# Optimization experiments

Measured on AMD Instinct MI355X. Metric: run time of the kernel, lower is better.

The kernel has to match this reference:

```python
"""One layer of a hybrid diffusion / flow-matching backbone over latent tokens.

Two parallel token-mixer branches read the same adaLN-modulated, RMS-normalised input:
  A) FNet-style Fourier mixing: real part of the 2-D DFT over (positions, group channels), 4 channel groups.
  B) 2-D neighbourhood attention (NATTEN style) over the latent grid: a clamped min(8, ROWS) x 16 window of
     latent keys plus ALL context keys in one softmax; learned per-head 2-D relative position bias, QK-norm,
     2-D axial rotary on latent queries / keys.
Each branch carries a SiLU gate path (Mamba-block widening), is projected to D_MODEL, and the branches are merged
by per-channel sigmoid gates computed from the input (Griffin-style), followed by one output projection.
Context tokens form an un-noised prefix of the same trunk (same weights, modulated by c_ctx) and only read context.

Inputs:  x (BATCH, SEQ, D_MODEL), c (BATCH, D_MODEL), ctx (BATCH, CTX_LEN, D_MODEL), c_ctx (D_MODEL,), per-layer weights.
Output:  latent stream (BATCH, SEQ, D_MODEL).
"""
import jax, jax.numpy as jnp
from jax import lax

D_MODEL = 2048
BATCH = 8
SEQ = 2048
DEPTH = 1

GRID_W = 64
CTX_LEN = 256
N_HEADS = 16
HEAD_DIM = D_MODEL // N_HEADS
ATTN_WIDTH = N_HEADS * HEAD_DIM
F_GROUPS = 4
F_GROUP_DIM = D_MODEL // 8
F_WIDTH = F_GROUPS * F_GROUP_DIM
MAX_WIN_R = 8
WIN_C = 16
ROT_PER_AXIS = HEAD_DIM // 2
ROPE_BASE = 10000.0
EPS = 1e-6

OFF_ZF = F_WIDTH
OFF_Q = 2 * F_WIDTH
OFF_K = OFF_Q + ATTN_WIDTH
OFF_V = OFF_K + ATTN_WIDTH
OFF_ZA = OFF_V + ATTN_WIDTH
OFF_GF = OFF_ZA + ATTN_WIDTH
OFF_GA = OFF_GF + D_MODEL
IN_WIDTH = OFF_GA + D_MODEL
SPLIT_POINTS = (OFF_ZF, OFF_Q, OFF_K, OFF_V, OFF_ZA, OFF_GF, OFF_GA)


def _rms(x):
    xf = x.astype(jnp.float32)
    return (xf * lax.rsqrt(jnp.mean(xf * xf, axis=-1, keepdims=True) + EPS)).astype(x.dtype)


def _qk_norm(x, gain):
    return _rms(x) * gain.astype(x.dtype)


def _heads(t):
    B, N, _ = t.shape
    return t.reshape(B, N, N_HEADS, HEAD_DIM).transpose(0, 2, 1, 3)


def _merge_heads(t):
    B, H, N, Dh = t.shape
    return t.transpose(0, 2, 1, 3).reshape(B, N, H * Dh)


def _axial_rope(n_tok):
    t = jnp.arange(n_tok)
    pos = jnp.stack([t // GRID_W, t % GRID_W], axis=-1).astype(jnp.float32)
    n_freq = ROT_PER_AXIS // 2
    inv_freq = ROPE_BASE ** (-jnp.arange(n_freq, dtype=jnp.float32) / n_freq)
    ang = pos[..., None] * inv_freq
    return jnp.cos(ang), jnp.sin(ang)


def _apply_rope(x, cos, sin):
    B, H, N, Dh = x.shape
    xr = x.reshape(B, H, N, 2, 2, ROT_PER_AXIS // 2)
    x0, x1 = xr[..., 0, :], xr[..., 1, :]
    cos = cos.astype(x.dtype)
    sin = sin.astype(x.dtype)
    out = jnp.stack([x0 * cos - x1 * sin, x1 * cos + x0 * sin], axis=-2)
    return out.reshape(B, H, N, Dh)


def _fourier_mix(u):
    B, N, _ = u.shape
    ug = u.reshape(B, N, F_GROUPS, F_GROUP_DIM).astype(jnp.float32)
    y = jnp.fft.fft2(ug, axes=(1, 3), norm="ortho").real
    return y.reshape(B, N, F_WIDTH).astype(u.dtype)


def _merge_branches(u_f, z_f, o, z_a, g_f, g_a, w_f_out, w_a_out, w_out):
    y_f = (_fourier_mix(u_f) * jax.nn.silu(z_f)) @ w_f_out
    y_a = (o * jax.nn.silu(z_a)) @ w_a_out
    y = jax.nn.sigmoid(g_f) * y_f + jax.nn.sigmoid(g_a) * y_a
    return y @ w_out


def _neighbourhood_attention(q, k, v, k_ctx, v_ctx, rpb):
    B, H, S, Dh = q.shape
    rows = S // GRID_W
    win_r = min(MAX_WIN_R, rows)
    scale = HEAD_DIM ** -0.5
    qg = q.reshape(B, H, rows, GRID_W, Dh)
    kg = k.reshape(B, H, rows, GRID_W, Dh)
    vg = v.reshape(B, H, rows, GRID_W, Dh)
    cols = jnp.arange(GRID_W)
    col_start = jnp.clip(cols - WIN_C // 2, 0, GRID_W - WIN_C)
    col_idx = col_start[:, None] + jnp.arange(WIN_C)[None, :]
    dc_idx = col_idx - cols[:, None] + (WIN_C - 1)

    def one_row(r):
        r_start = jnp.clip(r - win_r // 2, 0, rows - win_r)
        q_r = lax.dynamic_index_in_dim(qg, r, axis=2, keepdims=False)
        k_band = lax.dynamic_slice_in_dim(kg, r_start, win_r, axis=2)
        v_band = lax.dynamic_slice_in_dim(vg, r_start, win_r, axis=2)
        k_nb = k_band[:, :, :, col_idx, :]
        v_nb = v_band[:, :, :, col_idx, :]
        dr_idx = r_start + jnp.arange(win_r) - r + (MAX_WIN_R - 1)
        bias = rpb[:, dr_idx[:, None, None], dc_idx[None, :, :]]
        bias = bias.transpose(0, 2, 1, 3).reshape(H, GRID_W, win_r * WIN_C).astype(jnp.float32)
        s_loc = jnp.einsum('bhqd,bhiqjd->bhqij', q_r, k_nb).reshape(B, H, GRID_W, win_r * WIN_C)
        s_ctx = jnp.einsum('bhqd,bhld->bhql', q_r, k_ctx)
        logits = jnp.concatenate([s_loc.astype(jnp.float32) * scale + bias,
                                  s_ctx.astype(jnp.float32) * scale], axis=-1)
        p = jax.nn.softmax(logits, axis=-1).astype(v.dtype)
        n_loc = win_r * WIN_C
        p_loc = p[..., :n_loc].reshape(B, H, GRID_W, win_r, WIN_C)
        p_ctx = p[..., n_loc:]
        return (jnp.einsum('bhqij,bhiqjd->bhqd', p_loc, v_nb)
                + jnp.einsum('bhql,bhld->bhqd', p_ctx, v_ctx))

    out = lax.map(one_row, jnp.arange(rows))
    return out.transpose(1, 2, 0, 3, 4).reshape(B, H, S, Dh)


def _latent_mixer(h, k_ctx, v_ctx, w_in, q_gain, k_gain, rpb, w_f_out, w_a_out, w_out):
    S = h.shape[1]
    u_f, z_f, q, k, v, z_a, g_f, g_a = jnp.split(h @ w_in, SPLIT_POINTS, axis=-1)
    cos, sin = _axial_rope(S)
    q = _apply_rope(_qk_norm(_heads(q), q_gain), cos, sin)
    k = _apply_rope(_qk_norm(_heads(k), k_gain), cos, sin)
    o = _merge_heads(_neighbourhood_attention(q, k, _heads(v), k_ctx, v_ctx, rpb))
    return _merge_branches(u_f, z_f, o, z_a, g_f, g_a, w_f_out, w_a_out, w_out)


def _context_kv(h_ctx, w_in, k_gain):
    k, v = jnp.split(h_ctx @ w_in[:, OFF_K:OFF_ZA], [ATTN_WIDTH], axis=-1)
    return _qk_norm(_heads(k), k_gain), _heads(v)


def _context_mixer(h_ctx, w_in, q_gain, k_gain, w_f_out, w_a_out, w_out):
    u_f, z_f, q, k, v, z_a, g_f, g_a = jnp.split(h_ctx @ w_in, SPLIT_POINTS, axis=-1)
    q = _qk_norm(_heads(q), q_gain)
    k = _qk_norm(_heads(k), k_gain)
    v = _heads(v)
    logits = jnp.einsum('bhqd,bhkd->bhqk', q, k).astype(jnp.float32) * (HEAD_DIM ** -0.5)
    p = jax.nn.softmax(logits, axis=-1).astype(v.dtype)
    o = _merge_heads(jnp.einsum('bhqk,bhkd->bhqd', p, v))
    return _merge_branches(u_f, z_f, o, z_a, g_f, g_a, w_f_out, w_a_out, w_out), k, v


def setup_inputs(seed: int = 0) -> dict:
    key = jax.random.key(seed)
    ks = jax.random.split(key, 14)
    f32 = jnp.float32
    nrm = lambda k, shape, s: jax.random.normal(k, shape, f32) * s
    return {
        "x": nrm(ks[0], (BATCH, SEQ, D_MODEL), 1.0),
        "c": nrm(ks[1], (BATCH, D_MODEL), 1.0),
        "ctx": nrm(ks[2], (BATCH, CTX_LEN, D_MODEL), 1.0),
        "c_ctx": nrm(ks[3], (D_MODEL,), 1.0),
        "w_mod": nrm(ks[4], (DEPTH, D_MODEL, 3 * D_MODEL), D_MODEL ** -0.5),
        "b_mod": nrm(ks[5], (DEPTH, 3 * D_MODEL), 0.02),
        "w_in": nrm(ks[6], (DEPTH, D_MODEL, IN_WIDTH), D_MODEL ** -0.5),
        "q_gain": 1.0 + nrm(ks[7], (DEPTH, HEAD_DIM), 0.02),
        "k_gain": 1.0 + nrm(ks[8], (DEPTH, HEAD_DIM), 0.02),
        "rpb": nrm(ks[9], (DEPTH, N_HEADS, 2 * MAX_WIN_R - 1, 2 * WIN_C - 1), 0.1),
        "w_f_out": nrm(ks[10], (DEPTH, F_WIDTH, D_MODEL), F_WIDTH ** -0.5),
        "w_a_out": nrm(ks[11], (DEPTH, ATTN_WIDTH, D_MODEL), ATTN_WIDTH ** -0.5),
        "w_out": nrm(ks[12], (DEPTH, D_MODEL, D_MODEL), D_MODEL ** -0.5),
    }


def reference(x, c, ctx, c_ctx, w_mod, b_mod, w_in, q_gain, k_gain, rpb, w_f_out, w_a_out, w_out):
    silu_c = jax.nn.silu(c)
    silu_cc = jax.nn.silu(c_ctx)
    for l in range(DEPTH):
        mod_x = silu_c @ w_mod[l] + b_mod[l]
        mod_c = silu_cc @ w_mod[l] + b_mod[l]
        shift_x, scale_x, gate_x = jnp.split(mod_x[:, None, :], 3, axis=-1)
        shift_c, scale_c, gate_c = jnp.split(mod_c, 3, axis=-1)
        h_ctx = _rms(ctx) * (1.0 + scale_c) + shift_c
        h_x = _rms(x) * (1.0 + scale_x) + shift_x
        if l < DEPTH - 1:
            y_ctx, k_ctx, v_ctx = _context_mixer(h_ctx, w_in[l], q_gain[l], k_gain[l],
                                                 w_f_out[l], w_a_out[l], w_out[l])
            ctx_next = ctx + gate_c * y_ctx
        else:
            k_ctx, v_ctx = _context_kv(h_ctx, w_in[l], k_gain[l])
            ctx_next = ctx
        y_x = _latent_mixer(h_x, k_ctx, v_ctx, w_in[l], q_gain[l], k_gain[l], rpb[l],
                            w_f_out[l], w_a_out[l], w_out[l])
        x = x + gate_x * y_x
        ctx = ctx_next
    return x
```

## Files before the change

kernel.hip:

```cpp
#include <hip/hip_runtime.h>
#include <stdint.h>
#include <string.h>
#include <stdio.h>

typedef unsigned short bf16_t;
typedef short bf16x8 __attribute__((ext_vector_type(8)));
typedef float f32x4 __attribute__((ext_vector_type(4)));
typedef unsigned u32x4 __attribute__((ext_vector_type(4)));
typedef unsigned u32x2 __attribute__((ext_vector_type(2)));

constexpr int D = 2048, NB = 8, S = 2048, L = 256, NH = 16, HD = 128, FW = 1024, INW = 14336;
constexpr int OFF_ZF = 1024, OFF_Q = 2048, OFF_K = 4096, OFF_V = 6144, OFF_ZA = 8192, OFF_GF = 10240, OFF_GA = 12288;
constexpr size_t MiB = 1u << 20;
constexpr float QSCALE = 0.08838834764831845f * 1.4426950408889634f;
constexpr size_t WS_UZ = 0, WS_Q = 64 * MiB, WS_K = 128 * MiB, WS_V = 192 * MiB, WS_SZA = 256 * MiB, WS_SGF = 320 * MiB, WS_SGA = 384 * MiB,
                 WS_KC = 448 * MiB, WS_VC = 456 * MiB, WS_WFA = 464 * MiB, WS_WO = 476 * MiB, WS_DFTA = 484 * MiB,
                 WS_CTL = 500 * MiB, WS_MOD = 501 * MiB, WS_ROPE = 502 * MiB, WS_CS = 503 * MiB, WS_MODP = 504 * MiB, WS_END = 512 * MiB;
constexpr size_t DO_H = 0, DO_HC = 64 * MiB, DO_WIN = 72 * MiB, DO_PQT = 0;

__device__ __forceinline__ unsigned f2bf(float f) { unsigned u = __float_as_uint(f); return (u + 0x7fffu + ((u >> 16) & 1u)) >> 16; }
__device__ __forceinline__ float bf2f(unsigned h) { return __uint_as_float(h << 16); }
__device__ __forceinline__ float silu_f(float z) { return z / (1.0f + expf(-z)); }
__device__ __forceinline__ float sigm_f(float z) { return 1.0f / (1.0f + expf(-z)); }
__device__ __forceinline__ float wave_sum(float v) {
// ... 39 lines not shown
__device__ __forceinline__ void xcd_barrier_complete(unsigned* bar, unsigned x, unsigned& nloc, unsigned& nx) {
    const unsigned G = gridDim.x * gridDim.y * gridDim.z;
    unsigned sum, cnt, mine, sp = 0u;
    for (;;) {
        sum = 0u; cnt = 0u; mine = 0u;
#pragma unroll
        for (unsigned j = 0; j < 16; ++j) { const unsigned c = xb_ld(&bar[XB_XCNT(j)]); sum += c; cnt += (c > 0u) ? 1u : 0u; mine = (j == x) ? c : mine; }
        if (sum == G) break;
        __builtin_amdgcn_s_sleep(1);
        if ((++sp & 255u) == 0u) { if (xb_ld(&bar[XB_TMO])) break; if (sp > XB_SPIN_CAP) { atomicAdd(&bar[XB_TMO], 1u); break; } }
    }
    nloc = mine > 0u ? mine : 1u; nx = cnt > 0u ? cnt : 1u;
}
__device__ __forceinline__ void xcd_barrier(const XcdBarrier& b) {
    asm volatile("s_waitcnt vmcnt(0)" ::: "memory");
    __syncthreads();
    if (threadIdx.x == 0) {
        unsigned* bar = b.bar;
        __builtin_amdgcn_s_waitcnt(0);
        unsigned nloc = b.st[0], nx = b.st[1];
        if (nloc == 0u) { xcd_barrier_complete(bar, b.x, nloc, nx); b.st[0] = nloc; b.st[1] = nx; }
        const unsigned old = xb_add(&bar[XB_XSUB(b.x)], 1u);
        const unsigned gen = old / nloc;
        if (old + 1u == (gen + 1u) * nloc) {
            __builtin_amdgcn_fence(__ATOMIC_RELEASE, "agent");
            asm volatile("s_waitcnt vmcnt(0)" ::: "memory");
            const unsigned og = xb_add(&bar[XB_TOP], 1u);
            const unsigned tg = og / nx;
            if (og + 1u == (tg + 1u) * nx) xb_add(&bar[XB_TOPGEN], 1u);
            else XB_SPIN(xb_ld(&bar[XB_TOPGEN]) == tg, bar);
            __builtin_amdgcn_fence(__ATOMIC_ACQUIRE, "agent");
            xb_add(&bar[XB_XGEN(b.x)], 1u);
            asm volatile("s_waitcnt vmcnt(0)" ::: "memory");
        } else {
            XB_SPIN(xb_ld(&bar[XB_XGEN(b.x)]) == gen, bar);
            __builtin_amdgcn_fence(__ATOMIC_ACQUIRE, "agent");
            asm volatile("s_waitcnt vmcnt(0)" ::: "memory");
        }
    }
    __syncthreads();
}

namespace pg8 {
constexpr int BM = 256, BK = 64, HALF = 128, HTB = HALF * BK * 2, STAGE_BYTES = 8 * HTB;
__host__ __device__ __forceinline__ int lds_byte(int r, int c) { const int st = (r >> 4) * 2 + (c >> 5), rr = r & 15, cc = c & 31, ob = rr * 64 + cc * 2; return st * 1024 + (ob ^ (((ob >> 9) & 1) << 5)); }
__host__ __device__ __forceinline__ void stage_rc(int b, int& R, int& C) { const int st = b / 1024, sb = b % 1024, swz = sb ^ (((sb >> 9) & 1) << 5); R = (st >> 1) * 16 + swz / 64; C = (st & 1) * 32 + (swz % 64) / 2; }
__host__ __device__ __forceinline__ int perm32(int rho) { const int n = rho >> 4, i = rho & 15; return 8 * (i >> 2) + 4 * n + (i & 3); }
struct Unit { int pm, pn, x0, x1, nt, keep; long aoff, boff; };
struct Gemm { const bf16_t* A; const bf16_t* Bt; int lda, ldb; };
__device__ __forceinline__ unsigned cvt_pk_bf16(float lo, float hi) { unsigned r; asm volatile("v_cvt_pk_bf16_f32 %0, %1, %2" : "=v"(r) : "v"(lo), "v"(hi)); return r; }

template <class Epi, class Sched>
__device__ __forceinline__ void gemm_phase(LAS unsigned char* lds, const Gemm g, const Sched& S, const Epi& E) {
    const int tid = threadIdx.x, wid = __builtin_amdgcn_readfirstlane(tid >> 6), lane = tid & 63, wr = wid >> 2, wc = wid & 3, fr = lane & 15, fq = lane >> 4;
    unsigned voffA[2], voffB[2];
#pragma unroll
    for (int i = 0; i < 2; ++i) { int R, C; stage_rc(tid * 16 + i * 8192, R, C); const int Rb = 64 * (R >> 5) + perm32(R & 31);
        voffA[i] = (unsigned)(R * g.lda + C) * 2u; voffB[i] = (unsigned)(Rb * g.ldb + C) * 2u; }
    const size_t kstep = (size_t)(BK * 2);
    const size_t hstepA = (size_t)HALF * g.lda * 2, hstepB = (size_t)32 * g.ldb * 2;
    const unsigned ldsw = (unsigned)wid * 1024u;
    const int aoff = lds_byte(wr * 64 + fr, fq * 8), boff = lds_byte(wc * 32 + fr, fq * 8);
#define PG8_SA(b, h) (((b) * 2 + (h)) * HTB)
#define PG8_SB(b, h) ((4 + (b) * 2 + (h)) * HTB)
#define PG8_STAGE(bufoff, gbase, voff) do { _Pragma("unroll") for (int _i = 0; _i < 2; ++_i) \
        __builtin_amdgcn_global_load_lds((const unsigned*)((const char*)(gbase) + (voff)[_i]), (LAS unsigned*)(lds + (bufoff) + ldsw + _i * 8192), 16, 0, 0); } while (0)
#define PG8_LDA(dst, b, h) do { _Pragma("unroll") for (int m = 0; m < 4; ++m) _Pragma("unroll") for (int k = 0; k < 2; ++k) dst[m][k] = *(const LAS bf16x8*)(lds + PG8_SA(b, h) + aoff + m * 2048 + k * 1024); } while (0)
#define PG8_LDB(dst, b, h) do { _Pragma("unroll") for (int n = 0; n < 2; ++n) _Pragma("unroll") for (int k = 0; k < 2; ++k) dst[n][k] = *(const LAS bf16x8*)(lds + PG8_SB(b, h) + boff + n * 2048 + k * 1024); } while (0)
#define PG8_MMA(ai, bj, At, Bt) do { __builtin_amdgcn_s_setprio(1); _Pragma("unroll") for (int m = 0; m < 4; ++m) _Pragma("unroll") for (int n = 0; n < 2; ++n) _Pragma("unroll") for (int k = 0; k < 2; ++k) \
        acc[ai][bj][m][n] = __builtin_amdgcn_mfma_f32_16x16x32_bf16(Bt[n][k], At[m][k], acc[ai][bj][m][n], 0, 0, 0); __builtin_amdgcn_s_setprio(0); } while (0)
#define PG8_WAIT_V(n) asm volatile("s_waitcnt vmcnt(" #n ")" ::: "memory")
#define PG8_WAIT_L(n) asm volatile("s_waitcnt lgkmcnt(" #n ")" ::: "memory")
#define PG8_BAR __builtin_amdgcn_s_barrier()
#define PG8_SCHED __builtin_amdgcn_sched_barrier(0)
    Unit cur, nxt; int ui = 0;
    if (!S.next(0, cur)) return;
    f32x4 acc[2][2][4][2];
#pragma unroll
    for (int a = 0; a < 2; ++a)
#pragma unroll
        for (int b = 0; b < 2; ++b)
#pragma unroll
            for (int m = 0; m < 4; ++m)
#pragma unroll
                for (int n = 0; n < 2; ++n) acc[a][b][m][n] = (f32x4){0.f, 0.f, 0.f, 0.f};
    bf16x8 At[4][2], B0[2][2], B1[2][2];
    const char* cA = (const char*)g.A + cur.aoff; const char* cB = (const char*)g.Bt + cur.boff;
    PG8_STAGE(PG8_SB(0, 0), cB, voffB); PG8_STAGE(PG8_SB(0, 1), cB + hstepB, voffB); PG8_STAGE(PG8_SA(0, 0), cA, voffA); PG8_STAGE(PG8_SA(0, 1), cA + hstepA, voffA);
    if (wr == 1) PG8_BAR;
    PG8_WAIT_V(2); PG8_BAR;
    PG8_STAGE(PG8_SB(1, 0), cB + kstep, voffB); PG8_STAGE(PG8_SA(1, 0), cA + kstep, voffA); PG8_STAGE(PG8_SB(1, 1), cB + hstepB + kstep, voffB);
    PG8_WAIT_V(6); PG8_BAR;
    for (;;) {
        const bool has_next = S.next(ui + 1, nxt);
        const char* nA = has_next ? (const char*)g.A + nxt.aoff : cA; const char* nB = has_next ? (const char*)g.Bt + nxt.boff : cB;
        int nt = cur.nt; asm volatile("" : "+s"(nt));
        for (int t = 0; t < nt; t += 2) {
            const bool last = (t == nt - 2);
            const char* a1 = cA + (size_t)(t + 1) * kstep;
            const char* a2 = last ? nA : cA + (size_t)(t + 2) * kstep; const char* b2 = last ? nB : cB + (size_t)(t + 2) * kstep;
            const char* a3 = a2 + kstep; const char* b3 = b2 + kstep;
            PG8_LDB(B0, 0, 0); PG8_LDB(B1, 0, 1); PG8_SCHED; PG8_LDA(At, 0, 0); PG8_STAGE(PG8_SA(1, 1), a1 + hstepA, voffA);
            PG8_WAIT_V(8); PG8_WAIT_L(0); PG8_BAR; PG8_MMA(0, 0, At, B0); PG8_MMA(0, 1, At, B1); PG8_BAR; PG8_SCHED;
            PG8_LDA(At, 0, 1); PG8_STAGE(PG8_SB(0, 0), b2, voffB); PG8_STAGE(PG8_SB(0, 1), b2 + hstepB, voffB); PG8_STAGE(PG8_SA(0, 0), a2, voffA);
            PG8_WAIT_V(8); PG8_WAIT_L(0); PG8_BAR; PG8_MMA(1, 0, At, B0); PG8_MMA(1, 1, At, B1); PG8_BAR; PG8_SCHED;
            PG8_LDB(B0, 1, 0); PG8_LDB(B1, 1, 1); PG8_SCHED; PG8_LDA(At, 1, 0); PG8_STAGE(PG8_SA(0, 1), a2 + hstepA, voffA);
            PG8_WAIT_V(8); PG8_WAIT_L(0); PG8_BAR; PG8_MMA(0, 0, At, B0); PG8_MMA(0, 1, At, B1); PG8_BAR; PG8_SCHED;
// ... 203 lines not shown
                for (int bj = 0; bj < 2; ++bj) {
                    const size_t o = base + (size_t)(ai * 128 + m * 16) * D + bj * 32;
                    const u32x4 gf = *(const u32x4*)(SGF + o), ga = *(const u32x4*)(SGA + o);
                    f32x4& v0 = acc[ai][bj][m][0]; f32x4& v1 = acc[ai][bj][m][1];
                    v0[0] *= bflo(gf[0]) * __builtin_amdgcn_rcpf(bflo(ga[0])); v0[1] *= bfhi(gf[0]) * __builtin_amdgcn_rcpf(bfhi(ga[0]));
                    v0[2] *= bflo(gf[1]) * __builtin_amdgcn_rcpf(bflo(ga[1])); v0[3] *= bfhi(gf[1]) * __builtin_amdgcn_rcpf(bfhi(ga[1]));
                    v1[0] *= bflo(gf[2]) * __builtin_amdgcn_rcpf(bflo(ga[2])); v1[1] *= bfhi(gf[2]) * __builtin_amdgcn_rcpf(bfhi(ga[2]));
                    v1[2] *= bflo(gf[3]) * __builtin_amdgcn_rcpf(bflo(ga[3])); v1[3] *= bfhi(gf[3]) * __builtin_amdgcn_rcpf(bfhi(ga[3]));
                    if (bj == 1) asm volatile("" ::: "memory");
                }
    }
    __device__ __forceinline__ void operator()(f32x4 (&acc)[2][2][4][2], const pg8::Unit& u, int wr, int wc, int fr, int fq, LAS unsigned char*, int, int) const {
        if (u.x0 == 0) { mid(acc, u, wr, wc, fr, fq); return; }
        const size_t base = (size_t)(u.pm * 256 + wr * 64 + fr) * D + u.pn * 256 + wc * 64 + 8 * fq;
#pragma unroll
        for (int ai = 0; ai < 2; ++ai)
#pragma unroll
            for (int m = 0; m < 4; ++m)
#pragma unroll
                for (int bj = 0; bj < 2; ++bj) {
                    const size_t o = base + (size_t)(ai * 128 + m * 16) * D + bj * 32;
                    const u32x4 ga = *(const u32x4*)(SGA + o);
                    const f32x4 v0 = acc[ai][bj][m][0], v1 = acc[ai][bj][m][1];
                    u32x4 w; w[0] = pg8::cvt_pk_bf16(v0[0] * bflo(ga[0]), v0[1] * bfhi(ga[0])); w[1] = pg8::cvt_pk_bf16(v0[2] * bflo(ga[1]), v0[3] * bfhi(ga[1]));
                    w[2] = pg8::cvt_pk_bf16(v1[0] * bflo(ga[2]), v1[1] * bfhi(ga[2])); w[3] = pg8::cvt_pk_bf16(v1[2] * bflo(ga[3]), v1[3] * bfhi(ga[3]));
                    *(u32x4*)(SGF + o) = w;
                }
    }
};
struct EpiOut {
    const float* x; const float* mod; float* out;
    __device__ __forceinline__ void operator()(f32x4 (&acc)[2][2][4][2], const pg8::Unit& u, int wr, int wc, int fr, int fq, LAS unsigned char*, int, int) const {
        const int col = u.pn * 256 + wc * 64 + 8 * fq;
        const float* gate = mod + (size_t)(u.pm >> 3) * 3 * D + 2 * D + col;
        f32x4 gt[2][2];
#pragma unroll
        for (int bj = 0; bj < 2; ++bj) { gt[bj][0] = *(const f32x4*)(gate + bj * 32); gt[bj][1] = *(const f32x4*)(gate + bj * 32 + 4); }
#pragma unroll
        for (int ai = 0; ai < 2; ++ai)
#pragma unroll
            for (int m = 0; m < 4; ++m) {
                const size_t o = (size_t)(u.pm * 256 + ai * 128 + wr * 64 + m * 16 + fr) * D + col;
#pragma unroll
                for (int bj = 0; bj < 2; ++bj)
#pragma unroll
                    for (int n = 0; n < 2; ++n) { const f32x4 xv = *(const f32x4*)(x + o + bj * 32 + n * 4); *(f32x4*)(out + o + bj * 32 + n * 4) = xv + gt[bj][n] * acc[ai][bj][m][n]; }
            }
    }
};

namespace natt {
typedef short v4i16_t __attribute__((ext_vector_type(4)));
__device__ __forceinline__ v4i16_t vtr(const LAS unsigned char* p) { return __builtin_amdgcn_ds_read_tr16_b64_v4i16((LAS v4i16_t*)p); }
struct Tensors { bf16_t* Q; const bf16_t* K; const bf16_t* V; const bf16_t* KC; const bf16_t* VC; const bf16_t* SZA; const float* rpb; const float* shift; };

__device__ __forceinline__ void pair(const LAS unsigned char* Kb, const LAS unsigned char* Vb, int keybase, const bf16x8 (&qf)[4], f32x4 (&o)[8], float& lsum,
                                     int fr, int fq, bool local, const int (&dcv)[2][4], const LAS float* Trow, float shift) {
    f32x4 sx = (f32x4){0.f, 0.f, 0.f, 0.f}, sy = (f32x4){0.f, 0.f, 0.f, 0.f};
    const int krow = keybase + fr;
#pragma unroll
    for (int ks = 0; ks < 4; ++ks) {
        const int pos = ((4 * ks + fq) ^ (krow & 15)) * 16;
        const bf16x8 kx = *(const LAS bf16x8*)(Kb + krow * 256 + pos), ky = *(const LAS bf16x8*)(Kb + (krow + 16) * 256 + pos);
        sx = __builtin_amdgcn_mfma_f32_16x16x32_bf16(kx, qf[ks], sx, 0, 0, 0);
        sy = __builtin_amdgcn_mfma_f32_16x16x32_bf16(ky, qf[ks], sy, 0, 0, 0);
    }
    float px[4], py[4];
#pragma unroll
    for (int j = 0; j < 4; ++j) {
        if (local) {
            const int ix = dcv[0][j], iy = dcv[1][j];
            const float bx = Trow[ix < 0 ? 0 : ix], by = Trow[iy < 0 ? 0 : iy];
            px[j] = ix < 0 ? 0.f : __builtin_amdgcn_exp2f(sx[j] + bx - shift);
            py[j] = iy < 0 ? 0.f : __builtin_amdgcn_exp2f(sy[j] + by - shift);
        } else { px[j] = __builtin_amdgcn_exp2f(sx[j] - shift); py[j] = __builtin_amdgcn_exp2f(sy[j] - shift); }
    }
    lsum += ((px[0] + px[1]) + (px[2] + px[3])) + ((py[0] + py[1]) + (py[2] + py[3]));
    u32x4 pw; pw[0] = pg8::cvt_pk_bf16(px[0], px[1]); pw[1] = pg8::cvt_pk_bf16(px[2], px[3]); pw[2] = pg8::cvt_pk_bf16(py[0], py[1]); pw[3] = pg8::cvt_pk_bf16(py[2], py[3]);
    const bf16x8 pb = __builtin_bit_cast(bf16x8, pw);
    const int vrow = keybase + 4 * fq + (fr >> 2), sw = (vrow & 7) << 1;
    const LAS unsigned char* vp = Vb + vrow * 256 + (fr & 1) * 8;
    const int ch = (fr & 3) >> 1;
#pragma unroll
    for (int db = 0; db < 8; ++db) {
        const int pos = ((2 * db + ch) ^ sw) * 16;
        const v4i16_t vx = vtr(vp + pos), vy = vtr(vp + 16 * 256 + pos);
        const bf16x8 vf = (bf16x8){vx[0], vx[1], vx[2], vx[3], vy[0], vy[1], vy[2], vy[3]};
        o[db] = __builtin_amdgcn_mfma_f32_16x16x32_bf16(vf, pb, o[db], 0, 0, 0);
    }
}

__device__ __forceinline__ void attn_phase(LAS unsigned char* lds, const Tensors& T, int vcu) {
    const int tid = threadIdx.x, lane = tid & 63, wid = __builtin_amdgcn_readfirstlane(tid >> 6), fr = lane & 15, fq = lane >> 4;
    const int bh = vcu >> 1, b = bh >> 4, h = bh & 15;
    LAS float* Tb = (LAS float*)(lds + XCH_OFF);
    for (int i = tid; i < 465; i += NWAVES * 64) Tb[i] = T.rpb[h * 465 + i] * 1.4426950408889634f;
    const float shift = T.shift[0];
    const int s = wid & 3, wq = wid >> 2;
    const int cw = (s == 0) ? 0 : (s == 1) ? 8 : (s == 2) ? 24 : 32;
    const int c = 16 * s + fr, cst = min(max(c - 8, 0), 48);
    int dcv[2][4];
#pragma unroll
    for (int blk = 0; blk < 2; ++blk)
#pragma unroll
        for (int j = 0; j < 4; ++j) { const int kc = cw + 16 * blk + 4 * fq + j; dcv[blk][j] = (kc >= cst && kc < cst + 16) ? (kc - c + 15) : -1; }
    const bool isV = wid >= 4;
    const int drow = 16 * (wid & 3) + (lane >> 4), dp = lane & 15;
    for (int ui = 0; ui < 8; ++ui) {
        const int rp = (vcu & 1) * 8 + ui, r0 = 2 * rp, qrow = r0 + wq;
        const int rs0 = min(max(r0 - 4, 0), 24), rs1 = min(max(r0 - 3, 0), 24), rsq = wq ? rs1 : rs0;
        const int ntile = 4 + (rs1 + 8 - rs0);
        const size_t qtok = (size_t)b * S + qrow * 64 + 16 * s + fr;
        bf16_t* qp = T.Q + qtok * D + h * HD;
        bf16x8 qf[4];
#pragma unroll
        for (int ks = 0; ks < 4; ++ks) qf[ks] = *(const bf16x8*)(qp + 32 * ks + 8 * fq);
        f32x4 o[8];
#pragma unroll
        for (int db = 0; db < 8; ++db) o[db] = (f32x4){0.f, 0.f, 0.f, 0.f};
        float lsum = 0.f;
#define NATT_ISSUE(j) do { const int j_ = (j); const bf16_t* src_; \
            if (j_ < 4) src_ = (isV ? T.VC : T.KC) + ((size_t)b * L + 64 * j_) * D + h * HD; \
            else src_ = (isV ? T.V : T.K) + ((size_t)b * S + (rs0 + j_ - 4) * 64) * D + h * HD; \
            LAS unsigned char* dst_ = lds + (j_ & 1) * 32768 + (isV ? 16384 : 0) + (wid & 3) * 4096; \
            _Pragma("unroll") for (int e_ = 0; e_ < 4; ++e_) { const int row_ = drow + 4 * e_; const int c_ = isV ? (dp ^ ((row_ & 7) << 1)) : (dp ^ (row_ & 15)); \
                __builtin_amdgcn_global_load_lds((const unsigned*)(src_ + (size_t)row_ * D + c_ * 8), (LAS unsigned*)(dst_ + e_ * 1024), 16, 0, 0); } } while (0)
        NATT_ISSUE(0);
        for (int j = 0; j < ntile; ++j) {
            asm volatile("s_waitcnt vmcnt(0) lgkmcnt(0)" ::: "memory"); __builtin_amdgcn_s_barrier(); asm volatile("" ::: "memory");
            if (j + 1 < ntile) NATT_ISSUE(j + 1);
            const LAS unsigned char* Kb = lds + (j & 1) * 32768; const LAS unsigned char* Vb = Kb + 16384;
            if (j < 4) {
                pair(Kb, Vb, 0, qf, o, lsum, fr, fq, false, dcv, Tb, shift);
                pair(Kb, Vb, 32, qf, o, lsum, fr, fq, false, dcv, Tb, shift);
            } else {
                const int kr = rs0 + j - 4;
                if (kr >= rsq && kr < rsq + 8) pair(Kb, Vb, cw, qf, o, lsum, fr, fq, true, dcv, Tb + (kr - qrow + 7) * 31, shift);
            }
        }
#undef NATT_ISSUE
        asm volatile("s_waitcnt lgkmcnt(0)" ::: "memory"); __builtin_amdgcn_s_barrier(); asm volatile("" ::: "memory");
        lsum += __shfl_xor(lsum, 16); lsum += __shfl_xor(lsum, 32);
        const float inv = 1.0f / lsum;
        const bf16_t* zp = T.SZA + qtok * D + h * HD + 4 * fq;
#pragma unroll
        for (int db = 0; db < 8; ++db) {
            const u32x2 z = *(const u32x2*)(zp + 16 * db);
            u32x2 w; w[0] = pg8::cvt_pk_bf16(o[db][0] * inv * bflo(z[0]), o[db][1] * inv * bfhi(z[0])); w[1] = pg8::cvt_pk_bf16(o[db][2] * inv * bflo(z[1]), o[db][3] * inv * bfhi(z[1]));
            *(u32x2*)(qp + 16 * db + 4 * fq) = w;
        }
    }
}
}

struct MArgs { const float* in[13]; float* out; unsigned char* ws; int ph_lo, ph_hi, li, pad; };
struct Frame {
    LAS unsigned char* lds; volatile LAS unsigned* MISC; unsigned* ctl; int tid, lane, wave, vcu, G;
};
__device__ __forceinline__ unsigned pk2(float lo, float hi) { return f2bf(lo) | (f2bf(hi) << 16); }

__device__ __forceinline__ void p0_transpose_item(const float* W, int K, int N, bf16_t* WT, int ldo, int koff, LAS float* scr, int item, int lane) {
    const int nblk = N / 32, kb = item / nblk, nb = item % nblk, k0 = 64 * kb, n0 = 32 * nb;
#pragma unroll 8
    for (int i = 0; i < 32; ++i) { const int kk = 2 * i + (lane >> 5); scr[kk * 33 + (lane & 31)] = W[(size_t)(k0 + kk) * N + n0 + (lane & 31)]; }
    LDS_WAIT(); asm volatile("" ::: "memory");
    const int c = lane & 7;
#pragma unroll
    for (int j = 0; j < 4; ++j) { const int n = (lane >> 3) + 8 * j; const LAS float* s = scr + (8 * c) * 33 + n;
        u32x4 o; o[0] = pk2(s[0 * 33], s[1 * 33]); o[1] = pk2(s[2 * 33], s[3 * 33]); o[2] = pk2(s[4 * 33], s[5 * 33]); o[3] = pk2(s[6 * 33], s[7 * 33]);
        *(u32x4*)(WT + (size_t)(n0 + n) * ldo + koff + k0 + 8 * c) = o; }
    LDS_WAIT(); asm volatile("" ::: "memory");
}
__device__ __forceinline__ void p0_mod_item(const float* c, const float* cctx, const float* wmod, const float* bmod, float* mod, LAS float* scr, int item, int lane) {
    const int j0 = item * 16, kq = lane >> 4, jj = lane & 15;
    float acc[9];
#pragma unroll
    for (int b = 0; b < 9; ++b) acc[b] = 0.f;
    for (int k0 = 0; k0 < D; k0 += 256) {
#pragma unroll 4
        for (int i = 0; i < 36; ++i) { const int idx = i * 64 + lane, b = idx >> 8, kk = idx & 255; const float v = (b < 8) ? c[b * D + k0 + kk] : cctx[k0 + kk]; scr[idx] = silu_f(v); }
        LDS_WAIT(); asm volatile("" ::: "memory");
#pragma unroll 8
        for (int i = 0; i < 64; ++i) { const int k = 4 * i + kq; const float w = wmod[(size_t)(k0 + k) * (3 * D) + j0 + jj];
#pragma unroll
            for (int b = 0; b < 9; ++b) acc[b] += scr[b * 256 + k] * w; }
        LDS_WAIT(); asm volatile("" ::: "memory");
    }
#pragma unroll
    for (int b = 0; b < 9; ++b) { float a = acc[b]; a += __shfl_xor(a, 16); a += __shfl_xor(a, 32); if (kq == 0) mod[b * 3 * D + j0 + jj] = a + bmod[j0 + jj]; }
}
__device__ __forceinline__ void p0_table_item(float2* rope, bf16_t* CS, bf16_t* DFTA, const float* qg, const float* kg, const float* rpbp, float* shiftp, int item, int lane) {
    if (item == 0) {
        for (int i = 0; i < 32; ++i) { const int gid = i * 64 + lane, pos = gid >> 5, j = gid & 31;
            const float invf = exp2f(-(float)j * 0.41524101186092029f); const float ang = (float)pos * invf; float sn, cs; sincosf(ang, &sn, &cs);
            rope[gid] = make_float2(cs, sn); }
        float mq = fmaxf(fabsf(qg[lane]), fabsf(qg[lane + 64])), mk = fmaxf(fabsf(kg[lane]), fabsf(kg[lane + 64])), mb = 0.f;
        for (int i = lane; i < NH * 465; i += 64) mb = fmaxf(mb, rpbp[i]);
        mq = wave_max(mq); mk = wave_max(mk); mb = wave_max(mb);
        if (lane == 0) shiftp[0] = (11.313708498984761f * mq * mk + mb) * 1.4426950408889634f;
    } else if (item <= 32) {
        const int base = (item - 1) * 4096;
#pragma unroll
        for (int i = 0; i < 8; ++i) { const int e0 = base + (i * 64 + lane) * 8; unsigned w[4];
#pragma unroll
            for (int q = 0; q < 4; ++q) { float v[2];
#pragma unroll
                for (int z = 0; z < 2; ++z) { const int e = e0 + 2 * q + z, part = e >> 16, cp = (e >> 8) & 255, cc = e & 255, mm = (cp * cc) & 255;
                    v[z] = (part == 0 ? cospif((float)mm * (1.0f / 128.0f)) : sinpif((float)mm * (1.0f / 128.0f))) * 0.0625f; }
                w[q] = pk2(v[0], v[1]); }
            *(u32x4*)(CS + e0) = (u32x4){w[0], w[1], w[2], w[3]}; }
    } else {
        const int k1 = item - 33;
#pragma unroll
        for (int i = 0; i < 8; ++i) { const int kk0 = (i * 64 + lane) * 8; unsigned w[4];
#pragma unroll
            for (int q = 0; q < 4; ++q) { float v[2];
#pragma unroll
                for (int z = 0; z < 2; ++z) { const int kk = kk0 + 2 * q + z, part = kk >> 11, n = kk & 2047, mm = (k1 * n) & 2047;
                    v[z] = (part == 0 ? cospif((float)mm * (1.0f / 1024.0f)) : -sinpif((float)mm * (1.0f / 1024.0f))) * 0.022097086912079608f; }
                w[q] = pk2(v[0], v[1]); }
            *(u32x4*)(DFTA + (size_t)k1 * 4096 + kk0) = (u32x4){w[0], w[1], w[2], w[3]}; }
    }
}
__device__ __forceinline__ void p1_hnorm_row(const float* src, const float* shift, const float* scale, bf16_t* dst, int lane) {
    f32x4 v[8]; float ss = 0.f;
#pragma unroll
    for (int j = 0; j < 8; ++j) { v[j] = *(const f32x4*)(src + (j * 64 + lane) * 4); ss += (v[j][0] * v[j][0] + v[j][1] * v[j][1]) + (v[j][2] * v[j][2] + v[j][3] * v[j][3]); }
    ss = wave_sum(ss);
    const float rstd = 1.0f / sqrtf(ss * (1.0f / D) + 1e-6f);
#pragma unroll
    for (int j = 0; j < 8; ++j) {
        const int k = (j * 64 + lane) * 4;
        const f32x4 sc = *(const f32x4*)(scale + k), sh = *(const f32x4*)(shift + k);
        u32x2 o;
        o[0] = pk2(v[j][0] * rstd * (1.f + sc[0]) + sh[0], v[j][1] * rstd * (1.f + sc[1]) + sh[1]);
        o[1] = pk2(v[j][2] * rstd * (1.f + sc[2]) + sh[2], v[j][3] * rstd * (1.f + sc[3]) + sh[3]);
        *(u32x2*)(dst + k) = o;
    }
}

__global__ void __launch_bounds__(NWAVES * 64, 2) mega_fwd(MArgs args) {
    extern __shared__ __attribute__((aligned(16))) unsigned char lds_raw[];
    Frame F;
    F.lds = (LAS unsigned char*)lds_raw;
    F.MISC = (volatile LAS unsigned*)(F.lds + MISC_OFF);
    F.tid = threadIdx.x; F.lane = F.tid & 63; F.wave = __builtin_amdgcn_readfirstlane(F.tid >> 6);
    F.G = gridDim.x; { const int bx = blockIdx.x; F.vcu = (F.G % 8 == 0) ? (bx % 8) * (F.G / 8) + bx / 8 : bx; }
    unsigned char* ws = args.ws; unsigned char* dob = (unsigned char*)args.out;
    F.ctl = (unsigned*)(ws + WS_CTL);
    const float* x = args.in[0]; const float* c = args.in[1]; const float* ctx = args.in[2]; const float* cctx = args.in[3];
    const float* wmod = args.in[4]; const float* bmod = args.in[5]; const float* win = args.in[6];
    const float* qg = args.in[7]; const float* kg = args.in[8]; const float* rpb = args.in[9];
    float* shiftp = (float*)(ws + WS_ROPE + 65536);
    const float* wf = args.in[10]; const float* wa = args.in[11]; const float* wo = args.in[12];
    bf16_t* Wfa_t = (bf16_t*)(ws + WS_WFA); bf16_t* Wo_t = (bf16_t*)(ws + WS_WO); bf16_t* DFTA = (bf16_t*)(ws + WS_DFTA); bf16_t* CS = (bf16_t*)(ws + WS_CS);
    float* mod = (float*)(ws + WS_MOD); float2* rope = (float2*)(ws + WS_ROPE);
    bf16_t* H = (bf16_t*)(dob + DO_H); bf16_t* Win_t = (bf16_t*)(dob + DO_WIN);
    for (int u = F.tid; u < (LDS_BYTES - LDSCTL_OFF) / 4; u += NWAVES * 64) ((LAS unsigned*)(F.lds + LDSCTL_OFF))[u] = 0u;
    __syncthreads();
    XcdBarrier bar = xcd_barrier_post(F.ctl + CW_BAR + args.li * XCD_BAR_WORDS, F.MISC + 8);
    const int lo = args.ph_lo, hi = args.ph_hi;
#define IN(k) (lo <= (k) && (k) < hi)
#define BOTH(k) (IN(k) && IN((k) + 1))

    if (IN(0)) {
        LAS float* scr = (LAS float*)(F.lds + F.wave * 16384);
        const int gw = F.wave * F.G + F.vcu, NGW = F.G * NWAVES;
        constexpr int I_MOD = 384, I_TAB = 33 + 2048, I_WO = 32 * 64, I_WF = 16 * 64, I_WA = 32 * 64, I_WIN = 32 * (INW / 32);
        constexpr int NITEMS = I_MOD + I_TAB + I_WO + I_WF + I_WA + I_WIN;
        for (int it = gw; it < NITEMS; it += NGW) {
            int r = it;
            if (r < I_MOD) { p0_mod_item(c, cctx, wmod, bmod, mod, scr, r, F.lane); continue; } r -= I_MOD;
            if (r < I_TAB) { p0_table_item(rope, CS, DFTA, qg, kg, rpb, shiftp, r, F.lane); continue; } r -= I_TAB;
            if (r < I_WO) { p0_transpose_item(wo, D, D, Wo_t, D, 0, scr, r, F.lane); continue; } r -= I_WO;
            if (r < I_WF) { p0_transpose_item(wf, FW, D, Wfa_t, 3072, 0, scr, r, F.lane); continue; } r -= I_WF;
            if (r < I_WA) { p0_transpose_item(wa, D, D, Wfa_t, 3072, 1024, scr, r, F.lane); continue; } r -= I_WA;
            p0_transpose_item(win, D, INW, Win_t, D, 0, scr, r, F.lane);
        }
        if (BOTH(0)) xcd_barrier(bar);
    }
    if (IN(1)) {
        const int gw = F.vcu * NWAVES + F.wave, NGW = F.G * NWAVES;
        for (int row = gw; row < NB * S + NB * L; row += NGW) {
            const float* src; int mb;
            if (row < NB * S) { src = x + (size_t)row * D; mb = row / S; } else { src = ctx + (size_t)(row - NB * S) * D; mb = 8; }
            p1_hnorm_row(src, mod + (size_t)mb * 3 * D, mod + (size_t)mb * 3 * D + D, H + (size_t)row * D, F.lane);
        }
        if (BOTH(1)) xcd_barrier(bar);
    }
    if (IN(2)) {
        pg8::Gemm g{H, Win_t, D, D};
        SchedInproj Sc{F.G, (int)blockIdx.x};
        EpiInproj E{ws, qg, kg, rope};
        pg8::gemm_phase<EpiInproj, SchedInproj>(F.lds, g, Sc, E);
        if (BOTH(2)) xcd_barrier(bar);
    }
    if (IN(3)) {
        pg8::Gemm g{CS, (const bf16_t*)(ws + WS_UZ), 256, D};
        SchedChan Sc{F.G, (int)blockIdx.x};
        EpiChan E{(bf16_t*)(dob + DO_PQT)};
        pg8::gemm_phase<EpiChan, SchedChan>(F.lds, g, Sc, E);
        natt::Tensors AT{(bf16_t*)(ws + WS_Q), (const bf16_t*)(ws + WS_K), (const bf16_t*)(ws + WS_V), (const bf16_t*)(ws + WS_KC), (const bf16_t*)(ws + WS_VC), (const bf16_t*)(ws + WS_SZA), rpb, shiftp};
        natt::attn_phase(F.lds, AT, F.vcu);
        if (BOTH(3)) xcd_barrier(bar);
    }
    if (IN(4)) {
        pg8::Gemm g{DFTA, (const bf16_t*)(dob + DO_PQT), 4096, 4096};
        SchedPos Sc{F.G, F.vcu};
        EpiPos E{(bf16_t*)(ws + WS_UZ)};
        pg8::gemm_phase<EpiPos, SchedPos>(F.lds, g, Sc, E);
        if (BOTH(4)) xcd_barrier(bar);
    }
    if (IN(5)) {
        pg8::Gemm g{(const bf16_t*)(ws + WS_UZ) + OFF_ZF, Wfa_t, D, 3072};
        SchedY Sc{F.G, (int)blockIdx.x, (long)(WS_Q - WS_UZ) - (long)OFF_ZF * 2};
        EpiY E{(bf16_t*)(ws + WS_SGF), (const bf16_t*)(ws + WS_SGA)};
        pg8::gemm_phase<EpiY, SchedY>(F.lds, g, Sc, E);
        if (BOTH(5)) xcd_barrier(bar);
    }
    if (IN(6)) {
        pg8::Gemm g{(const bf16_t*)(ws + WS_SGF), Wo_t, D, D};
        SchedRows Sc{F.G, (int)blockIdx.x};
        EpiOut E{x, mod, args.out};
        pg8::gemm_phase<EpiOut, SchedRows>(F.lds, g, Sc, E);
    }
#undef IN
#undef BOTH
}

extern "C" void kernel_launch(void* const* d_in, const int* in_sizes, int n_in, void* d_out, int out_size, void* d_ws, size_t ws_size, hipStream_t stream) {
    unsigned char* ws = (unsigned char*)d_ws;
    if (ws_size < WS_END || n_in != 13) return;
    static int grid = 0;
    if (grid == 0) {
        int dev = 0, cus = 0, per_cu = 0;
        if (hipGetDevice(&dev) != hipSuccess || hipDeviceGetAttribute(&cus, hipDeviceAttributeMultiprocessorCount, dev) != hipSuccess) { grid = -1; return; }
        if (hipFuncSetAttribute((const void*)mega_fwd, hipFuncAttributeMaxDynamicSharedMemorySize, LDS_BYTES) != hipSuccess) { grid = -1; return; }
        if (hipOccupancyMaxActiveBlocksPerMultiprocessor(&per_cu, (const void*)mega_fwd, NWAVES * 64, LDS_BYTES) != hipSuccess || per_cu < 1) { fprintf(stderr, "occupancy query: %d\n", per_cu); grid = -1; return; }
        (void)hipGetLastError();
        grid = cus;
    }
    if (grid != 256) return;
    (void)hipMemsetAsync(ws + WS_CTL, 0, 1 * MiB, stream);
    MArgs a; memset(&a, 0, sizeof(a));
    for (int i = 0; i < 13; ++i) a.in[i] = (const float*)d_in[i];
    a.out = (float*)d_out; a.ws = ws; a.ph_lo = 0; a.ph_hi = 7; a.li = 0;
    hipLaunchKernelGGL(mega_fwd, dim3(grid), dim3(NWAVES * 64), LDS_BYTES, stream, a);
}
```

Before: 1.872 ms.

## Rewrite weight transpose with register vectors, MFMA modulation, fast trig tables

The phase-0 weight transpose now goes through registers instead of LDS. Each lane issues sixteen nontemporal 128-bit row loads, packs them to bf16 and writes 32-byte transposed rows, and the work is reassigned per CU in larger tiles. The modulation matvec moves from scalar FMAs to fp32 MFMA 16x16x4, and the DFT table generation uses the hardware sin/cos builtins in place of sinpif/cospif, which may cost some accuracy. It also adds REP_* repetition macros for per-phase profiling (default 1, so inactive), an asm barrier on tid, and a separate output pointer in the attention tensors.

```diff
diff --git a/kernel.hip b/kernel.hip
--- a/kernel.hip
+++ b/kernel.hip
@@ -115,7 +115,8 @@
 
 template <class Epi, class Sched>
 __device__ __forceinline__ void gemm_phase(LAS unsigned char* lds, const Gemm g, const Sched& S, const Epi& E) {
-    const int tid = threadIdx.x, wid = __builtin_amdgcn_readfirstlane(tid >> 6), lane = tid & 63, wr = wid >> 2, wc = wid & 3, fr = lane & 15, fq = lane >> 4;
+    int tid = threadIdx.x; asm volatile("" : "+v"(tid));
+    const int wid = __builtin_amdgcn_readfirstlane(tid >> 6), lane = tid & 63, wr = wid >> 2, wc = wid & 3, fr = lane & 15, fq = lane >> 4;
     unsigned voffA[2], voffB[2];
 #pragma unroll
     for (int i = 0; i < 2; ++i) { int R, C; stage_rc(tid * 16 + i * 8192, R, C); const int Rb = 64 * (R >> 5) + perm32(R & 31);
@@ -425,7 +426,7 @@
 namespace natt {
 typedef short v4i16_t __attribute__((ext_vector_type(4)));
 __device__ __forceinline__ v4i16_t vtr(const LAS unsigned char* p) { return __builtin_amdgcn_ds_read_tr16_b64_v4i16((LAS v4i16_t*)p); }
-struct Tensors { bf16_t* Q; const bf16_t* K; const bf16_t* V; const bf16_t* KC; const bf16_t* VC; const bf16_t* SZA; const float* rpb; const float* shift; };
+struct Tensors { const bf16_t* Q; bf16_t* O; const bf16_t* K; const bf16_t* V; const bf16_t* KC; const bf16_t* VC; const bf16_t* SZA; const float* rpb; const float* shift; };
 
 __device__ __forceinline__ void pair(const LAS unsigned char* Kb, const LAS unsigned char* Vb, int keybase, const bf16x8 (&qf)[4], f32x4 (&o)[8], float& lsum,
                                      int fr, int fq, bool local, const int (&dcv)[2][4], const LAS float* Trow, float shift) {
@@ -464,7 +465,8 @@
 }
 
 __device__ __forceinline__ void attn_phase(LAS unsigned char* lds, const Tensors& T, int vcu) {
-    const int tid = threadIdx.x, lane = tid & 63, wid = __builtin_amdgcn_readfirstlane(tid >> 6), fr = lane & 15, fq = lane >> 4;
+    int tid = threadIdx.x; asm volatile("" : "+v"(tid));
+    const int lane = tid & 63, wid = __builtin_amdgcn_readfirstlane(tid >> 6), fr = lane & 15, fq = lane >> 4;
     const int bh = vcu >> 1, b = bh >> 4, h = bh & 15;
     LAS float* Tb = (LAS float*)(lds + XCH_OFF);
     for (int i = tid; i < 465; i += NWAVES * 64) Tb[i] = T.rpb[h * 465 + i] * 1.4426950408889634f;
@@ -484,7 +486,7 @@
         const int rs0 = min(max(r0 - 4, 0), 24), rs1 = min(max(r0 - 3, 0), 24), rsq = wq ? rs1 : rs0;
         const int ntile = 4 + (rs1 + 8 - rs0);
         const size_t qtok = (size_t)b * S + qrow * 64 + 16 * s + fr;
-        bf16_t* qp = T.Q + qtok * D + h * HD;
+        const bf16_t* qp = T.Q + qtok * D + h * HD; bf16_t* op = T.O + qtok * D + h * HD;
         bf16x8 qf[4];
 #pragma unroll
         for (int ks = 0; ks < 4; ++ks) qf[ks] = *(const bf16x8*)(qp + 32 * ks + 8 * fq);
@@ -520,11 +522,30 @@
         for (int db = 0; db < 8; ++db) {
             const u32x2 z = *(const u32x2*)(zp + 16 * db);
             u32x2 w; w[0] = pg8::cvt_pk_bf16(o[db][0] * inv * bflo(z[0]), o[db][1] * inv * bfhi(z[0])); w[1] = pg8::cvt_pk_bf16(o[db][2] * inv * bflo(z[1]), o[db][3] * inv * bfhi(z[1]));
-            *(u32x2*)(qp + 16 * db + 4 * fq) = w;
+            *(u32x2*)(op + 16 * db + 4 * fq) = w;
         }
     }
 }
 }
+
+#ifndef REP_P0
+#define REP_P0 1
+#endif
+#ifndef REP_P1
+#define REP_P1 1
+#endif
+#ifndef REP_P2
+#define REP_P2 1
+#endif
+#ifndef REP_P3C
+#define REP_P3C 1
+#endif
+#ifndef REP_ATT
+#define REP_ATT 1
+#endif
+#ifndef REP_P6
+#define REP_P6 1
+#endif
 
 struct MArgs { const float* in[13]; float* out; unsigned char* ws; int ph_lo, ph_hi, li, pad; };
 struct Frame {
@@ -532,35 +553,39 @@
 };
 __device__ __forceinline__ unsigned pk2(float lo, float hi) { return f2bf(lo) | (f2bf(hi) << 16); }
 
-__device__ __forceinline__ void p0_transpose_item(const float* W, int K, int N, bf16_t* WT, int ldo, int koff, LAS float* scr, int item, int lane) {
-    const int nblk = N / 32, kb = item / nblk, nb = item % nblk, k0 = 64 * kb, n0 = 32 * nb;
-#pragma unroll 8
-    for (int i = 0; i < 32; ++i) { const int kk = 2 * i + (lane >> 5); scr[kk * 33 + (lane & 31)] = W[(size_t)(k0 + kk) * N + n0 + (lane & 31)]; }
-    LDS_WAIT(); asm volatile("" ::: "memory");
-    const int c = lane & 7;
-#pragma unroll
-    for (int j = 0; j < 4; ++j) { const int n = (lane >> 3) + 8 * j; const LAS float* s = scr + (8 * c) * 33 + n;
-        u32x4 o; o[0] = pk2(s[0 * 33], s[1 * 33]); o[1] = pk2(s[2 * 33], s[3 * 33]); o[2] = pk2(s[4 * 33], s[5 * 33]); o[3] = pk2(s[6 * 33], s[7 * 33]);
-        *(u32x4*)(WT + (size_t)(n0 + n) * ldo + koff + k0 + 8 * c) = o; }
-    LDS_WAIT(); asm volatile("" ::: "memory");
+__device__ __forceinline__ void p0_transpose_item(const float* W, int N, bf16_t* WT, int ldo, int koff, int k0, int n0, int lane) {
+    f32x4 v[16];
+    const float* src = W + (size_t)k0 * N + n0 + 4 * lane;
+#pragma unroll
+    for (int kk = 0; kk < 16; ++kk) v[kk] = __builtin_nontemporal_load((const f32x4*)(src + (size_t)kk * N));
+#pragma unroll
+    for (int j = 0; j < 4; ++j) {
+        u32x4 a, b;
+        a[0] = pk2(v[0][j], v[1][j]); a[1] = pk2(v[2][j], v[3][j]); a[2] = pk2(v[4][j], v[5][j]); a[3] = pk2(v[6][j], v[7][j]);
+        b[0] = pk2(v[8][j], v[9][j]); b[1] = pk2(v[10][j], v[11][j]); b[2] = pk2(v[12][j], v[13][j]); b[3] = pk2(v[14][j], v[15][j]);
+        bf16_t* dst = WT + (size_t)(n0 + 4 * lane + j) * ldo + koff + k0;
+        *(u32x4*)dst = a; *(u32x4*)(dst + 8) = b;
+    }
 }
 __device__ __forceinline__ void p0_mod_item(const float* c, const float* cctx, const float* wmod, const float* bmod, float* mod, LAS float* scr, int item, int lane) {
-    const int j0 = item * 16, kq = lane >> 4, jj = lane & 15;
-    float acc[9];
-#pragma unroll
-    for (int b = 0; b < 9; ++b) acc[b] = 0.f;
+    const int j0 = item * 16, fq = lane >> 4, fr = lane & 15;
+    f32x4 acc0 = (f32x4){0.f, 0.f, 0.f, 0.f}, acc1 = (f32x4){0.f, 0.f, 0.f, 0.f};
     for (int k0 = 0; k0 < D; k0 += 256) {
 #pragma unroll 4
-        for (int i = 0; i < 36; ++i) { const int idx = i * 64 + lane, b = idx >> 8, kk = idx & 255; const float v = (b < 8) ? c[b * D + k0 + kk] : cctx[k0 + kk]; scr[idx] = silu_f(v); }
+        for (int i = 0; i < 64; ++i) { const int idx = i * 64 + lane, b = idx >> 8, kk = idx & 255; float v = 0.f; if (b < 9) { const float z = (b < 8) ? c[b * D + k0 + kk] : cctx[k0 + kk]; v = z / (1.0f + __expf(-z)); } scr[idx] = v; }
         LDS_WAIT(); asm volatile("" ::: "memory");
+        const float* wp = wmod + (size_t)(k0 + fq) * (3 * D) + j0 + fr;
 #pragma unroll 8
-        for (int i = 0; i < 64; ++i) { const int k = 4 * i + kq; const float w = wmod[(size_t)(k0 + k) * (3 * D) + j0 + jj];
-#pragma unroll
-            for (int b = 0; b < 9; ++b) acc[b] += scr[b * 256 + k] * w; }
+        for (int i = 0; i < 64; i += 2) {
+            const float w0 = wp[(size_t)(4 * i) * (3 * D)], w1 = wp[(size_t)(4 * i + 4) * (3 * D)];
+            const float a0 = scr[fr * 256 + 4 * i + fq], a1 = scr[fr * 256 + 4 * i + 4 + fq];
+            acc0 = __builtin_amdgcn_mfma_f32_16x16x4f32(a0, w0, acc0, 0, 0, 0);
+            acc1 = __builtin_amdgcn_mfma_f32_16x16x4f32(a1, w1, acc1, 0, 0, 0);
+        }
         LDS_WAIT(); asm volatile("" ::: "memory");
     }
 #pragma unroll
-    for (int b = 0; b < 9; ++b) { float a = acc[b]; a += __shfl_xor(a, 16); a += __shfl_xor(a, 32); if (kq == 0) mod[b * 3 * D + j0 + jj] = a + bmod[j0 + jj]; }
+    for (int r = 0; r < 4; ++r) { const int b = 4 * fq + r; if (b < 9) mod[b * 3 * D + j0 + fr] = acc0[r] + acc1[r] + bmod[j0 + fr]; }
 }
 __device__ __forceinline__ void p0_table_item(float2* rope, bf16_t* CS, bf16_t* DFTA, const float* qg, const float* kg, const float* rpbp, float* shiftp, int item, int lane) {
     if (item == 0) {
@@ -579,7 +604,7 @@
             for (int q = 0; q < 4; ++q) { float v[2];
 #pragma unroll
                 for (int z = 0; z < 2; ++z) { const int e = e0 + 2 * q + z, part = e >> 16, cp = (e >> 8) & 255, cc = e & 255, mm = (cp * cc) & 255;
-                    v[z] = (part == 0 ? cospif((float)mm * (1.0f / 128.0f)) : sinpif((float)mm * (1.0f / 128.0f))) * 0.0625f; }
+                    const float rev = (float)mm * (1.0f / 256.0f); v[z] = (part == 0 ? __builtin_amdgcn_cosf(rev) : __builtin_amdgcn_sinf(rev)) * 0.0625f; }
                 w[q] = pk2(v[0], v[1]); }
             *(u32x4*)(CS + e0) = (u32x4){w[0], w[1], w[2], w[3]}; }
     } else {
@@ -590,7 +615,7 @@
             for (int q = 0; q < 4; ++q) { float v[2];
 #pragma unroll
                 for (int z = 0; z < 2; ++z) { const int kk = kk0 + 2 * q + z, part = kk >> 11, n = kk & 2047, mm = (k1 * n) & 2047;
-                    v[z] = (part == 0 ? cospif((float)mm * (1.0f / 1024.0f)) : -sinpif((float)mm * (1.0f / 1024.0f))) * 0.022097086912079608f; }
+                    const float rev = (float)mm * (1.0f / 2048.0f); v[z] = (part == 0 ? __builtin_amdgcn_cosf(rev) : -__builtin_amdgcn_sinf(rev)) * 0.022097086912079608f; }
                 w[q] = pk2(v[0], v[1]); }
             *(u32x4*)(DFTA + (size_t)k1 * 4096 + kk0) = (u32x4){w[0], w[1], w[2], w[3]}; }
     }
@@ -636,23 +661,25 @@
 #define IN(k) (lo <= (k) && (k) < hi)
 #define BOTH(k) (IN(k) && IN((k) + 1))
 
-    if (IN(0)) {
+    for (int rep = 0; rep < REP_P0; ++rep) if (IN(0)) {
         LAS float* scr = (LAS float*)(F.lds + F.wave * 16384);
-        const int gw = F.wave * F.G + F.vcu, NGW = F.G * NWAVES;
-        constexpr int I_MOD = 384, I_TAB = 33 + 2048, I_WO = 32 * 64, I_WF = 16 * 64, I_WA = 32 * 64, I_WIN = 32 * (INW / 32);
-        constexpr int NITEMS = I_MOD + I_TAB + I_WO + I_WF + I_WA + I_WIN;
-        for (int it = gw; it < NITEMS; it += NGW) {
-            int r = it;
-            if (r < I_MOD) { p0_mod_item(c, cctx, wmod, bmod, mod, scr, r, F.lane); continue; } r -= I_MOD;
-            if (r < I_TAB) { p0_table_item(rope, CS, DFTA, qg, kg, rpb, shiftp, r, F.lane); continue; } r -= I_TAB;
-            if (r < I_WO) { p0_transpose_item(wo, D, D, Wo_t, D, 0, scr, r, F.lane); continue; } r -= I_WO;
-            if (r < I_WF) { p0_transpose_item(wf, FW, D, Wfa_t, 3072, 0, scr, r, F.lane); continue; } r -= I_WF;
-            if (r < I_WA) { p0_transpose_item(wa, D, D, Wfa_t, 3072, 1024, scr, r, F.lane); continue; } r -= I_WA;
-            p0_transpose_item(win, D, INW, Win_t, D, 0, scr, r, F.lane);
-        }
+        {   const int gw = F.wave * F.G + F.vcu;
+            constexpr int I_MOD = 384, I_TAB = 33 + 2048;
+            for (int it = gw; it < I_MOD + I_TAB; it += F.G * NWAVES) {
+                if (it < I_MOD) p0_mod_item(c, cctx, wmod, bmod, mod, scr, it, F.lane);
+                else p0_table_item(rope, CS, DFTA, qg, kg, rpb, shiftp, it - I_MOD, F.lane);
+            } }
+        {   constexpr int I_WIN = 16 * 56, I_WO = 16 * 8, I_WA = 16 * 8, I_WF = 8 * 8;
+            for (int wi = F.vcu; wi < I_WIN + I_WO + I_WA + I_WF; wi += F.G) {
+                int r = wi;
+                if (r < I_WIN) { const int kb = r & 15, nb = r >> 4; p0_transpose_item(win, INW, Win_t, D, 0, kb * 128 + F.wave * 16, nb * 256, F.lane); continue; } r -= I_WIN;
+                if (r < I_WO) { const int kb = r & 15, nb = r >> 4; p0_transpose_item(wo, D, Wo_t, D, 0, kb * 128 + F.wave * 16, nb * 256, F.lane); continue; } r -= I_WO;
+                if (r < I_WA) { const int kb = r & 15, nb = r >> 4; p0_transpose_item(wa, D, Wfa_t, 3072, 1024, kb * 128 + F.wave * 16, nb * 256, F.lane); continue; } r -= I_WA;
+                { const int kb = r & 7, nb = r >> 3; p0_transpose_item(wf, D, Wfa_t, 3072, 0, kb * 128 + F.wave * 16, nb * 256, F.lane); }
+            } }
         if (BOTH(0)) xcd_barrier(bar);
     }
-    if (IN(1)) {
+    for (int rep = 0; rep < REP_P1; ++rep) if (IN(1)) {
         const int gw = F.vcu * NWAVES + F.wave, NGW = F.G * NWAVES;
         for (int row = gw; row < NB * S + NB * L; row += NGW) {
             const float* src; int mb;
@@ -661,7 +688,7 @@
         }
         if (BOTH(1)) xcd_barrier(bar);
     }
-    if (IN(2)) {
+    for (int rep = 0; rep < REP_P2; ++rep) if (IN(2)) {
         pg8::Gemm g{H, Win_t, D, D};
         SchedInproj Sc{F.G, (int)blockIdx.x};
         EpiInproj E{ws, qg, kg, rope};
@@ -672,8 +699,9 @@
         pg8::Gemm g{CS, (const bf16_t*)(ws + WS_UZ), 256, D};
         SchedChan Sc{F.G, (int)blockIdx.x};
         EpiChan E{(bf16_t*)(dob + DO_PQT)};
-        pg8::gemm_phase<EpiChan, SchedChan>(F.lds, g, Sc, E);
-        natt::Tensors AT{(bf16_t*)(ws + WS_Q), (const bf16_t*)(ws + WS_K), (const bf16_t*)(ws + WS_V), (const bf16_t*)(ws + WS_KC), (const bf16_t*)(ws + WS_VC), (const bf16_t*)(ws + WS_SZA), rpb, shiftp};
+        for (int rep = 0; rep < REP_P3C; ++rep) pg8::gemm_phase<EpiChan, SchedChan>(F.lds, g, Sc, E);
+        natt::Tensors AT{(const bf16_t*)(ws + WS_Q), (bf16_t*)(ws + WS_Q), (const bf16_t*)(ws + WS_K), (const bf16_t*)(ws + WS_V), (const bf16_t*)(ws + WS_KC), (const bf16_t*)(ws + WS_VC), (const bf16_t*)(ws + WS_SZA), rpb, shiftp};
+        for (int rep = 1; rep < REP_ATT; ++rep) { natt::Tensors AD = AT; AD.O = (bf16_t*)(dob + 64 * MiB); natt::attn_phase(F.lds, AD, F.vcu); }
         natt::attn_phase(F.lds, AT, F.vcu);
         if (BOTH(3)) xcd_barrier(bar);
     }
@@ -691,7 +719,7 @@
         pg8::gemm_phase<EpiY, SchedY>(F.lds, g, Sc, E);
         if (BOTH(5)) xcd_barrier(bar);
     }
-    if (IN(6)) {
+    for (int rep = 0; rep < REP_P6; ++rep) if (IN(6)) {
         pg8::Gemm g{(const bf16_t*)(ws + WS_SGF), Wo_t, D, D};
         SchedRows Sc{F.G, (int)blockIdx.x};
         EpiOut E{x, mod, args.out};
```

Result: faster. 1.771 ms (-5.4%).
